# Optimization experiments

Hardware: AMD Instinct MI355X
Metric: run time of the kernel (lower is better)

The kernel has to match this reference:

```python
import jax, jax.numpy as jnp
from jax import lax

D_MODEL = 1024
BATCH = 8
SEQ = 2048
DEPTH = 2

HEAD_DIM = 64
DSA_HEADS = 4
DSA_TOPK = 256
IDX_HEADS = 8
IDX_DIM = 32
FOX_HEADS = 6
NSA_HEADS = 6
NSA_KV_GROUPS = 2
NSA_HPG = NSA_HEADS // NSA_KV_GROUPS
NSA_CMP_LEN = 32
NSA_CMP_STRIDE = 16
NSA_SEL_BLOCK = 64
NSA_SEL_N = 16
NSA_WINDOW = 512
NSA_Q_BLOCK = 64

Q_BLOCK = 128
ROPE_THETA = 10000.0
LN_EPS = 1e-5
ALPHA = (2.0 * DEPTH) ** 0.25
BETA = (8.0 * DEPTH) ** -0.25

DSA_W = DSA_HEADS * HEAD_DIM
FOX_W = FOX_HEADS * HEAD_DIM
NSA_W = NSA_HEADS * HEAD_DIM
NSA_KV_W = NSA_KV_GROUPS * HEAD_DIM
MIX_W = DSA_W + FOX_W + NSA_W

IN_SPLITS = (
    ("dsa_q", DSA_W), ("dsa_k", HEAD_DIM), ("dsa_v", HEAD_DIM),
    ("idx_q", IDX_HEADS * IDX_DIM), ("idx_k", IDX_DIM), ("idx_w", IDX_HEADS),
    ("fox_q", FOX_W), ("fox_k", FOX_W), ("fox_v", FOX_W), ("fox_f", FOX_HEADS),
    ("nsa_q", NSA_W),
    ("nsa_kc", NSA_KV_W), ("nsa_vc", NSA_KV_W),
    ("nsa_ks", NSA_KV_W), ("nsa_vs", NSA_KV_W),
    ("nsa_kw", NSA_KV_W), ("nsa_vw", NSA_KV_W),
    ("nsa_g", 3 * NSA_HEADS),
    ("gate", MIX_W),
)
IN_WIDTH = sum(w for _, w in IN_SPLITS)


def split_cols(h):
    out, off = {}, 0
    for name, w in IN_SPLITS:
        out[name] = h[..., off:off + w]
        off += w
    return out


def layer_norm(x, g, b):
    xf = x.astype(jnp.float32)
    mu = jnp.mean(xf, -1, keepdims=True)
    var = jnp.mean(jnp.square(xf - mu), -1, keepdims=True)
    return ((xf - mu) * lax.rsqrt(var + LN_EPS) * g + b).astype(x.dtype)


def rope(x, pos):
    half = x.shape[-1] // 2
    inv = ROPE_THETA ** (-jnp.arange(half, dtype=jnp.float32) / half)
    ang = pos.astype(jnp.float32)[:, None] * inv[None, :]
    cos = jnp.cos(ang)[:, None, :]
    sin = jnp.sin(ang)[:, None, :]
    x1, x2 = x[..., :half], x[..., half:]
    return jnp.concatenate([x1 * cos - x2 * sin, x1 * sin + x2 * cos], -1).astype(x.dtype)


def masked_softmax(s, mask):
    s = jnp.where(mask, s.astype(jnp.float32), -jnp.inf)
    m = jnp.max(s, -1, keepdims=True)
    m = jnp.where(jnp.isfinite(m), m, 0.0)
    e = jnp.where(mask, jnp.exp(s - m), 0.0)
    return e / jnp.maximum(jnp.sum(e, -1, keepdims=True), 1e-30)


def stack_blocks(out):
    nb, B, T, H, D = out.shape
    return out.transpose(1, 0, 2, 3, 4).reshape(B, nb * T, H, D)


def dsa_mixer(q, k, v, iq, ik, iw):
    B, S, H, D = q.shape
    topk = min(DSA_TOPK, S // 4)
    kpos = jnp.arange(S)
    scale = D ** -0.5
    gather = jax.vmap(lambda kb, ib: kb[ib])

    def block(i):
        t0 = i * Q_BLOCK
        tpos = t0 + jnp.arange(Q_BLOCK)
        qb = lax.dynamic_slice_in_dim(q, t0, Q_BLOCK, 1)
        iqb = lax.dynamic_slice_in_dim(iq, t0, Q_BLOCK, 1)
        iwb = lax.dynamic_slice_in_dim(iw, t0, Q_BLOCK, 1).astype(jnp.float32)
        isc = jnp.einsum("bthd,bsd->bths", iqb, ik).astype(jnp.float32)
        isc = jnp.einsum("bth,bths->bts", iwb, jax.nn.relu(isc))
        causal = kpos[None, :] <= tpos[:, None]
        isc = jnp.where(causal[None], isc, -jnp.inf)
        _, idx = lax.top_k(isc, topk)
        kg = gather(k, idx)
        vg = gather(v, idx)
        valid = idx <= tpos[None, :, None]
        s = jnp.einsum("bthd,btkd->bthk", qb, kg) * scale
        p = masked_softmax(s, valid[:, :, None, :])
        return jnp.einsum("bthk,btkd->bthd", p.astype(v.dtype), vg)

    return stack_blocks(lax.map(block, jnp.arange(S // Q_BLOCK)))


def fox_mixer(q, k, v, logf):
    B, S, H, D = q.shape
    cum = jnp.cumsum(logf.astype(jnp.float32), axis=1).transpose(0, 2, 1)
    kpos = jnp.arange(S)
    scale = D ** -0.5

    def block(i):
        t0 = i * Q_BLOCK
        tpos = t0 + jnp.arange(Q_BLOCK)
        qb = lax.dynamic_slice_in_dim(q, t0, Q_BLOCK, 1)
        cb = lax.dynamic_slice_in_dim(cum, t0, Q_BLOCK, 2)
        s = jnp.einsum("bthd,bshd->bhts", qb, k).astype(jnp.float32) * scale
        s = s + cb[:, :, :, None] - cum[:, :, None, :]
        causal = kpos[None, :] <= tpos[:, None]
        p = masked_softmax(s, causal)
        return jnp.einsum("bhts,bshd->bthd", p.astype(v.dtype), v)

    return stack_blocks(lax.map(block, jnp.arange(S // Q_BLOCK)))


def nsa_compress(kv, pe, w1, w2):
    B, S, G, D = kv.shape
    n_c = (S - NSA_CMP_LEN) // NSA_CMP_STRIDE + 1
    idx = jnp.arange(n_c)[:, None] * NSA_CMP_STRIDE + jnp.arange(NSA_CMP_LEN)[None, :]
    blocks = kv[:, idx] + pe[None, None, :, None, :]
    blocks = blocks.transpose(0, 1, 3, 2, 4).reshape(B, n_c, G, NSA_CMP_LEN * D)
    return jax.nn.silu(blocks @ w1) @ w2


def nsa_mixer(q, q_rot, kc, vc, ks, vs, kw, vw, gates):
    B, S, G, J, D = q.shape
    n_c = kc.shape[1]
    nsb = S // NSA_SEL_BLOCK
    n_sel = min(NSA_SEL_N, nsb)
    scale = D ** -0.5
    cstart = jnp.arange(n_c) * NSA_CMP_STRIDE
    cend = cstart + NSA_CMP_LEN - 1
    bstart = jnp.arange(nsb) * NSA_SEL_BLOCK
    overlap = ((cstart[:, None] < bstart[None, :] + NSA_SEL_BLOCK)
               & (cstart[:, None] + NSA_CMP_LEN > bstart[None, :])).astype(jnp.float32)
    ks_t = ks.transpose(0, 2, 1, 3)
    vs_t = vs.transpose(0, 2, 1, 3)
    pad = ((0, 0), (NSA_WINDOW, 0), (0, 0), (0, 0))
    kw_pad = jnp.pad(kw, pad)
    vw_pad = jnp.pad(vw, pad)
    gather = jax.vmap(jax.vmap(lambda kk, ii: kk[ii]))
    jb = jnp.arange(nsb)
    tok_off = jnp.arange(NSA_SEL_BLOCK)

    def block(i):
        T = NSA_Q_BLOCK
        t0 = i * T
        tpos = t0 + jnp.arange(T)
        qb = lax.dynamic_slice_in_dim(q, t0, T, 1)
        qrb = lax.dynamic_slice_in_dim(q_rot, t0, T, 1)
        gb = lax.dynamic_slice_in_dim(gates, t0, T, 1)
        s = jnp.einsum("btgjd,bcgd->bgjtc", qb, kc) * scale
        p_cmp = masked_softmax(s, cend[None, :] <= tpos[:, None])
        o_cmp = jnp.einsum("bgjtc,bcgd->btgjd", p_cmp.astype(vc.dtype), vc)
        score = jnp.einsum("bgjtc,cn->bgtn", p_cmp, overlap)
        cur = tpos // NSA_SEL_BLOCK
        forced = (jb[None, :] == 0) | (jb[None, :] == cur[:, None]) | (jb[None, :] == cur[:, None] - 1)
        future = bstart[None, :] > tpos[:, None]
        score = jnp.where(forced, jnp.inf, jnp.where(future, -jnp.inf, score))
        _, blk = lax.top_k(score, n_sel)
        tok = (blk[..., None] * NSA_SEL_BLOCK + tok_off).reshape(B, G, T, n_sel * NSA_SEL_BLOCK)
        kg = gather(ks_t, tok)
        vg = gather(vs_t, tok)
        s = jnp.einsum("btgjd,bgtnd->bgjtn", qrb, kg) * scale
        p = masked_softmax(s, (tok <= tpos[None, None, :, None])[:, :, None])
        o_slc = jnp.einsum("bgjtn,bgtnd->btgjd", p.astype(vs.dtype), vg)
        kwb = lax.dynamic_slice_in_dim(kw_pad, t0, NSA_WINDOW + T, 1)
        vwb = lax.dynamic_slice_in_dim(vw_pad, t0, NSA_WINDOW + T, 1)
        kpos = t0 - NSA_WINDOW + jnp.arange(NSA_WINDOW + T)
        wmask = ((kpos[None, :] <= tpos[:, None]) & (kpos[None, :] > tpos[:, None] - NSA_WINDOW)
                 & (kpos[None, :] >= 0))
        s = jnp.einsum("btgjd,bkgd->bgjtk", qrb, kwb) * scale
        p = masked_softmax(s, wmask)
        o_win = jnp.einsum("bgjtk,bkgd->btgjd", p.astype(vw.dtype), vwb)
        o = (gb[:, :, 0, :, :, None] * o_cmp + gb[:, :, 1, :, :, None] * o_slc
             + gb[:, :, 2, :, :, None] * o_win)
        return o.reshape(B, T, G * J, D)

    return stack_blocks(lax.map(block, jnp.arange(S // NSA_Q_BLOCK)))


def hybrid_layer(x, c, w_ada, b_ada, w_in, b_f, cmp_pe, cmp_w1, cmp_w2, w_out, ln_g, ln_b):
    B, S, _ = x.shape
    pos = jnp.arange(S)
    shift, scale, gate = jnp.split(c @ w_ada + b_ada, 3, axis=-1)
    u = x * (1.0 + scale[:, None, :]) + shift[:, None, :]
    h = split_cols(u @ w_in)

    dq = rope(h["dsa_q"].reshape(B, S, DSA_HEADS, HEAD_DIM), pos)
    dk = rope(h["dsa_k"][:, :, None, :], pos)[:, :, 0]
    iq = rope(h["idx_q"].reshape(B, S, IDX_HEADS, IDX_DIM), pos)
    ik = rope(h["idx_k"][:, :, None, :], pos)[:, :, 0]
    iw = h["idx_w"] * (IDX_HEADS ** -0.5)
    o_dsa = dsa_mixer(dq, dk, h["dsa_v"], iq, ik, iw)

    fq = h["fox_q"].reshape(B, S, FOX_HEADS, HEAD_DIM)
    fk = h["fox_k"].reshape(B, S, FOX_HEADS, HEAD_DIM)
    fv = h["fox_v"].reshape(B, S, FOX_HEADS, HEAD_DIM)
    logf = jax.nn.log_sigmoid(h["fox_f"].astype(jnp.float32) + b_f)
    o_fox = fox_mixer(fq, fk, fv, logf)

    kvs = lambda name: h[name].reshape(B, S, NSA_KV_GROUPS, HEAD_DIM)
    nq = h["nsa_q"].reshape(B, S, NSA_HEADS, HEAD_DIM)
    nq_rot = rope(nq, pos)
    kc = nsa_compress(kvs("nsa_kc"), cmp_pe[0], cmp_w1[0], cmp_w2[0])
    vc = nsa_compress(kvs("nsa_vc"), cmp_pe[1], cmp_w1[1], cmp_w2[1])
    ks = rope(kvs("nsa_ks"), pos)
    kw = rope(kvs("nsa_kw"), pos)
    gates = jax.nn.sigmoid(h["nsa_g"].reshape(B, S, 3, NSA_KV_GROUPS, NSA_HPG))
    grp = lambda t: t.reshape(B, S, NSA_KV_GROUPS, NSA_HPG, HEAD_DIM)
    o_nsa = nsa_mixer(grp(nq), grp(nq_rot), kc, vc, ks, kvs("nsa_vs"), kw, kvs("nsa_vw"), gates)

    mix = jnp.concatenate([o_dsa.reshape(B, S, DSA_W), o_fox.reshape(B, S, FOX_W),
                           o_nsa.reshape(B, S, NSA_W)], axis=-1)
    y = (mix * jax.nn.silu(h["gate"])) @ w_out
    return layer_norm(ALPHA * x + (1.0 + gate[:, None, :]) * y, ln_g, ln_b)


def setup_inputs(seed: int = 0) -> dict:
    key = jax.random.key(seed)
    ks = jax.random.split(key, 12)
    D = D_MODEL
    L = NSA_CMP_LEN
    nrm = lambda k, shape, s: jax.random.normal(k, shape, jnp.float32) * s
    return {
        "x": nrm(ks[0], (BATCH, SEQ, D), 1.0),
        "c": nrm(ks[1], (BATCH, D), 1.0),
        "w_ada": nrm(ks[2], (DEPTH, D, 3 * D), 0.1 * D ** -0.5),
        "b_ada": nrm(ks[3], (DEPTH, 3 * D), 0.01),
        "w_in": nrm(ks[4], (DEPTH, D, IN_WIDTH), D ** -0.5),
        "b_f": jax.random.uniform(ks[5], (DEPTH, FOX_HEADS), jnp.float32, 1.0, 4.0),
        "cmp_pe": nrm(ks[6], (DEPTH, 2, L, HEAD_DIM), 0.1),
        "cmp_w1": nrm(ks[7], (DEPTH, 2, L * HEAD_DIM, HEAD_DIM), (L * HEAD_DIM) ** -0.5),
        "cmp_w2": nrm(ks[8], (DEPTH, 2, HEAD_DIM, HEAD_DIM), HEAD_DIM ** -0.5),
        "w_out": nrm(ks[9], (DEPTH, MIX_W, D), BETA * MIX_W ** -0.5),
        "ln_g": 1.0 + nrm(ks[10], (DEPTH, D), 0.01),
        "ln_b": nrm(ks[11], (DEPTH, D), 0.01),
    }


def reference(x, c, w_ada, b_ada, w_in, b_f, cmp_pe, cmp_w1, cmp_w2, w_out, ln_g, ln_b):
    for l in range(DEPTH):
        x = hybrid_layer(x, c, w_ada[l], b_ada[l], w_in[l], b_f[l], cmp_pe[l], cmp_w1[l],
                         cmp_w2[l], w_out[l], ln_g[l], ln_b[l])
    return x
```

## Files before the change

kernel.hip:

```cpp
#include <hip/hip_runtime.h>
#include <hip/hip_cooperative_groups.h>
#include <stdint.h>
#include <stdio.h>
namespace cg = cooperative_groups;

#define DEV __device__ __forceinline__
typedef unsigned short bf16_t;
typedef short bf16x8 __attribute__((ext_vector_type(8)));
typedef short s16x4 __attribute__((ext_vector_type(4)));
typedef float f32x16 __attribute__((ext_vector_type(16)));
typedef float f32x4 __attribute__((ext_vector_type(4)));
typedef float f32x2 __attribute__((ext_vector_type(2)));
typedef unsigned u32x4 __attribute__((ext_vector_type(4)));
typedef unsigned u32x2 __attribute__((ext_vector_type(2)));
typedef short v4i16_t __attribute__((ext_vector_type(4)));
#define LDSAS __attribute__((address_space(3)))

constexpr int NB = 8, S = 2048, DM = 1024, NTOK = NB * S;
constexpr int HP = 4160, UP = 1088, WP = 1088, ZP = 1088, W1P = 2112;
constexpr int C_DSAQ = 0, C_DSAK = 256, C_DSAV = 320, C_IDXQ = 384, C_IDXK = 640, C_MISC = 672, C_FOXQ = 704, C_FOXK = 1088, C_FOXV = 1472,
              C_NSAQ = 1856, C_KC = 2240, C_VC = 2368, C_KS = 2496, C_VS = 2624, C_KW = 2752, C_VW = 2880, C_GATE = 3008;
constexpr float LOG2E = 1.4426950408889634f;
constexpr float QS = 0.125f * LOG2E;
constexpr float ALPHA = 1.4142135623730951f;
// ... 27 lines not shown
};

#define OPAQUE_V(x) asm volatile("" : "+v"(x))
#define CR(r) (((r) & 3) + 8 * ((r) >> 2))
DEV int crow(int r, int h) { return (r & 3) + 8 * (r >> 2) + 4 * h; }
typedef __bf16 bf16x2_t __attribute__((ext_vector_type(2)));
DEV unsigned cvt_pk(float lo, float hi) { const f32x2 v = {lo, hi}; return __builtin_bit_cast(unsigned, __builtin_convertvector(v, bf16x2_t)); }
DEV float bf_lo(unsigned v) { return __uint_as_float(v << 16); }
DEV float bf_hi(unsigned v) { return __uint_as_float(v & 0xffff0000u); }
DEV f32x16 mfma(bf16x8 a, bf16x8 b, f32x16 c) { return __builtin_amdgcn_mfma_f32_32x32x16_bf16(a, b, c, 0, 0, 0); }
DEV float fexp2(float x) { return __builtin_amdgcn_exp2f(x); }
DEV s16x4 vtr(const char* p) { return __builtin_bit_cast(s16x4, __builtin_amdgcn_ds_read_tr16_b64_v4i16((LDSAS v4i16_t*)p)); }
DEV bf16x8 cat4(s16x4 a, s16x4 b) { bf16x8 r; r[0] = a[0]; r[1] = a[1]; r[2] = a[2]; r[3] = a[3]; r[4] = b[0]; r[5] = b[1]; r[6] = b[2]; r[7] = b[3]; return r; }
DEV u32x4 pack8(const float* v) { u32x4 r; r.x = cvt_pk(v[0], v[1]); r.y = cvt_pk(v[2], v[3]); r.z = cvt_pk(v[4], v[5]); r.w = cvt_pk(v[6], v[7]); return r; }
DEV float sigmoidf_(float v) { return 1.0f / (1.0f + __expf(-v)); }

DEV void sincos_acc(float a, float& sn, float& cs) {
    const float q = rintf(a * 0.6366197723675814f);
    float y = fmaf(-q, 1.5703125f, a); y = fmaf(-q, 4.837512969970703125e-4f, y); y = fmaf(-q, 7.54978995489188216e-8f, y);
    const float z = y * y;
    const float sp = y + y * z * (-1.6666654611e-1f + z * (8.3321608736e-3f + z * (-1.9515295891e-4f)));
    const float cp = 1.0f + z * (-0.5f + z * (4.166664568298827e-2f + z * (-1.388731625493765e-3f + z * 2.443315711809948e-5f)));
    const int qi = ((int)q) & 3;
    sn = (qi == 0) ? sp : (qi == 1) ? cp : (qi == 2) ? -sp : -cp;
    cs = (qi == 0) ? cp : (qi == 1) ? -sp : (qi == 2) ? -cp : sp;
}

DEV int win_srccol(int n) {
    if (n < 672) return n;
    if (n < 704) { const int j = n - 672; return j < 8 ? 672 + j : (j < 14 ? 1832 + (j - 8) : 2990 + (j - 14)); }
    if (n < 1856) return 680 + (n - 704);
    if (n < 3008) return 1838 + (n - 1856);
    if (n < 4032) return n;
    return -1;
}
DEV void transpose_unit(const float* __restrict__ src, int ldsrc, bf16_t* __restrict__ dst, int ldd, int n0, int k0, bool winmap, char* smem) {
    float* t = (float*)smem;
    int tid_ = threadIdx.x; OPAQUE_V(tid_); const int tid = tid_;
    {
        const int nn = tid & 63, n = n0 + nn; const int sc = winmap ? win_srccol(n) : n;
#pragma unroll
        for (int i = 0; i < 16; ++i) { const int kk = (tid >> 6) + 4 * i; t[kk * 65 + nn] = sc >= 0 ? src[(size_t)(k0 + kk) * ldsrc + sc] : 0.f; }
    }
    __syncthreads();
    {
        const int nn = tid >> 2, kq = tid & 3; float v[16];
#pragma unroll
        for (int j = 0; j < 16; ++j) v[j] = t[(kq * 16 + j) * 65 + nn];
        u32x4* d = (u32x4*)(dst + (size_t)(n0 + nn) * ldd + k0 + kq * 16);
        d[0] = pack8(v); d[1] = pack8(v + 8);
    }
    __syncthreads();
}
DEV void mod_unit(const Params& p, int L, int cgi, char* smem) {
    float* cs = (float*)smem;
    float* red = (float*)(smem + 32768);
    int tid_ = threadIdx.x; OPAQUE_V(tid_); const int tid = tid_;
#pragma unroll
    for (int i = 0; i < 32; ++i) cs[tid + 256 * i] = p.c[tid + 256 * i];
    __syncthreads();
    const int cc = tid & 31, kk = tid >> 5, col = cgi * 32 + cc;
    float acc[8];
#pragma unroll
    for (int b = 0; b < 8; ++b) acc[b] = 0.f;
    const float* w = p.w_ada + ((size_t)L * 1024 + kk * 128) * 3072 + col;
#pragma unroll 8
    for (int k = 0; k < 128; ++k) {
        const float wv = w[(size_t)k * 3072];
#pragma unroll
        for (int b = 0; b < 8; ++b) acc[b] = fmaf(cs[b * 1024 + kk * 128 + k], wv, acc[b]);
    }
#pragma unroll
    for (int b = 0; b < 8; ++b) red[(kk * 8 + b) * 32 + cc] = acc[b];
    __syncthreads();
    {
        const int b = tid >> 5; float s = p.b_ada[L * 3072 + col];
#pragma unroll
        for (int k2 = 0; k2 < 8; ++k2) s += red[(k2 * 8 + b) * 32 + cc];
        ((float*)(p.ws + WS_MOD))[(L * 8 + b) * 3072 + col] = s;
    }
    __syncthreads();
}
DEV void phase_prep(const Params& p, char* smem) {
    constexpr int N_MOD = 192, N_TAB = 384, N_WIN = 1024;
    constexpr int TOT = N_MOD + N_TAB + N_WIN;
    for (int u = blockIdx.x; u < TOT; u += gridDim.x) {
        int v = u;
        if (v < N_MOD) { mod_unit(p, v / 96, v % 96, smem); continue; }
        v -= N_MOD;
        if (v < N_TAB) {
            int tx_ = threadIdx.x; OPAQUE_V(tx_); const int idx = v * 256 + tx_;
            if (idx < 65536) {
                const int pos = idx >> 5, i = idx & 31; const float inv = powf(10000.0f, -(float)i / 32.0f);
                float sn, cs; sincos_acc((float)pos * inv, sn, cs);
                ((f32x2*)(p.ws + WS_CS64))[idx] = (f32x2){cs, sn};
            } else {
                const int id2 = idx - 65536; const int pos = id2 >> 4, i = id2 & 15; const float inv = powf(10000.0f, -(float)i / 16.0f);
                float sn, cs; sincos_acc((float)pos * inv, sn, cs);
                ((f32x2*)(p.ws + WS_CS32))[id2] = (f32x2){cs, sn};
            }
            continue;
        }
        v -= N_TAB;
        { const int nt = v >> 4, kt = v & 15;
            transpose_unit(p.w_in, 4032, (bf16_t*)(p.ws + WS_WINT), WP, nt * 64, kt * 64, true, smem); }
    }
}
DEV void prep_late_unit(const Params& p, int v, char* smem) {
    if (v < 1024) { const int nt = v >> 4, kt = v & 15;
        transpose_unit(p.w_in + (size_t)1024 * 4032, 4032, (bf16_t*)(p.ws + WS_WINT) + (size_t)4096 * WP, WP, nt * 64, kt * 64, true, smem); return; }
    v -= 1024;
    if (v < 512) { const int L = v >> 8, r = v & 255, nt = r >> 4, kt = r & 15;
        transpose_unit(p.w_out + (size_t)L * 1024 * 1024, 1024, (bf16_t*)(p.ws + WS_WOUTT) + (size_t)L * 1024 * WP, WP, nt * 64, kt * 64, false, smem); return; }
    v -= 512;
    { const int lk = v >> 5, kt = v & 31;
        transpose_unit(p.cmp_w1 + (size_t)lk * 2048 * 64, 64, (bf16_t*)(p.ws + WS_W1T) + (size_t)lk * 64 * W1P, W1P, 0, kt * 64, false, smem); }
}
DEV void phase_u1(const Params& p, char* smem) {
    const float* mod = (const float*)(p.ws + WS_MOD);
    bf16_t* U = (bf16_t*)(p.ws + WS_U);
    for (int u0 = blockIdx.x; u0 < 2048 + 1664; u0 += gridDim.x) {
        if (u0 >= 2048) { prep_late_unit(p, u0 - 2048, smem); continue; }
        const int u = u0;
        int tx_ = threadIdx.x; OPAQUE_V(tx_);
#pragma unroll
        for (int i = 0; i < 4; ++i) {
            const int e = tx_ + 256 * i, row = 8 * u + (e >> 7), c8 = (e & 127) * 8, b = row >> 11;
            const f32x4* xp = (const f32x4*)(p.x + (size_t)row * 1024 + c8);
            const f32x4* sh = (const f32x4*)(mod + (size_t)b * 3072 + c8);
            const f32x4* sc = (const f32x4*)(mod + (size_t)b * 3072 + 1024 + c8);
            float v[8];
#pragma unroll
            for (int q = 0; q < 2; ++q) { const f32x4 xv = xp[q], s1 = sc[q], s0 = sh[q];
#pragma unroll
                for (int k = 0; k < 4; ++k) v[4 * q + k] = fmaf(xv[k], 1.0f + s1[k], s0[k]); }
            *(u32x4*)(U + (size_t)row * UP + c8) = pack8(v);
        }
    }
}

constexpr int KP = 72, CTP = 132;
constexpr int GST = 24576;
DEV void gemm_kloop(const bf16_t* __restrict__ X, int ldx, const bf16_t* __restrict__ W, int ldw, int K, int m0, int n0, char* smem, f32x16 (&acc)[2][4], int tid) {
    const int lane = tid & 63, w = __builtin_amdgcn_readfirstlane(tid >> 6), wm = w >> 1, wn = w & 1, r32 = lane & 31, h = lane >> 5;
    const bf16_t* xg[4]; const bf16_t* wg[2];
#pragma unroll
    for (int i = 0; i < 4; ++i) { const int row = 16 * (4 * w + i) + (lane >> 2), kc = (lane & 3) ^ ((row >> 2) & 3); xg[i] = X + (size_t)(m0 + row) * ldx + kc * 8; }
#pragma unroll
    for (int i = 0; i < 2; ++i) { const int row = 16 * (2 * w + i) + (lane >> 2), kc = (lane & 3) ^ ((row >> 2) & 3); wg[i] = W + (size_t)(n0 + row) * ldw + kc * 8; }
#define GEMM_STAGE(kt, stb) do { \
        _Pragma("unroll") for (int i = 0; i < 4; ++i) __builtin_amdgcn_global_load_lds((const unsigned*)(xg[i] + (kt) * 32), (LDSAS unsigned*)(smem + (stb) + (4 * w + i) * 1024), 16, 0, 0); \
        _Pragma("unroll") for (int i = 0; i < 2; ++i) __builtin_amdgcn_global_load_lds((const unsigned*)(wg[i] + (kt) * 32), (LDSAS unsigned*)(smem + (stb) + 16384 + (2 * w + i) * 1024), 16, 0, 0); } while (0)
#pragma unroll
    for (int i = 0; i < 2; ++i)
#pragma unroll
        for (int j = 0; j < 4; ++j)
#pragma unroll
            for (int r = 0; r < 16; ++r) acc[i][j][r] = 0.f;
    const int nk = K / 32;
    int offA[2], offB[4];
#pragma unroll
    for (int i = 0; i < 2; ++i) { const int ra = wm * 64 + 32 * i + r32; offA[i] = 16384 + ra * 64 + ((h ^ ((ra >> 2) & 3)) << 4); }
#pragma unroll
    for (int j = 0; j < 4; ++j) { const int rb = wn * 128 + 32 * j + r32; offB[j] = rb * 64 + ((h ^ ((rb >> 2) & 3)) << 4); }
    GEMM_STAGE(0, 0); GEMM_STAGE(1, GST);
    int cur = 0, nxt = 2 * GST;
    for (int kt = 0; kt < nk; ++kt) {
        if (kt + 1 < nk) asm volatile("s_waitcnt vmcnt(6)" ::: "memory");
        else asm volatile("s_waitcnt vmcnt(0)" ::: "memory");
        __builtin_amdgcn_s_barrier();
        asm volatile("" ::: "memory");
        const char* st = smem + cur;
        bf16x8 a0[2], b0[4], a1[2], b1[4];
#pragma unroll
        for (int i = 0; i < 2; ++i) a0[i] = *(const bf16x8*)(st + offA[i]);
#pragma unroll
        for (int j = 0; j < 4; ++j) b0[j] = *(const bf16x8*)(st + offB[j]);
#pragma unroll
        for (int i = 0; i < 2; ++i) a1[i] = *(const bf16x8*)(st + (offA[i] ^ 32));
#pragma unroll
        for (int j = 0; j < 4; ++j) b1[j] = *(const bf16x8*)(st + (offB[j] ^ 32));
        __builtin_amdgcn_sched_barrier(0);
        const bool more = kt + 2 < nk;
        if (more) {
#pragma unroll
            for (int i = 0; i < 3; ++i) __builtin_amdgcn_global_load_lds((const unsigned*)(xg[i] + (kt + 2) * 32), (LDSAS unsigned*)(smem + nxt + (4 * w + i) * 1024), 16, 0, 0);
        }
        __builtin_amdgcn_sched_barrier(0);
#pragma unroll
        for (int i = 0; i < 2; ++i)
#pragma unroll
            for (int j = 0; j < 4; ++j) acc[i][j] = mfma(a0[i], b0[j], acc[i][j]);
        __builtin_amdgcn_sched_barrier(0);
        if (more) {
            __builtin_amdgcn_global_load_lds((const unsigned*)(xg[3] + (kt + 2) * 32), (LDSAS unsigned*)(smem + nxt + (4 * w + 3) * 1024), 16, 0, 0);
#pragma unroll
            for (int i = 0; i < 2; ++i) __builtin_amdgcn_global_load_lds((const unsigned*)(wg[i] + (kt + 2) * 32), (LDSAS unsigned*)(smem + nxt + 16384 + (2 * w + i) * 1024), 16, 0, 0);
        }
        __builtin_amdgcn_sched_barrier(0);
#pragma unroll
        for (int i = 0; i < 2; ++i)
#pragma unroll
            for (int j = 0; j < 4; ++j) acc[i][j] = mfma(a1[i], b1[j], acc[i][j]);
        nxt = cur; cur = cur == 2 * GST ? 0 : cur + GST;
    }
#undef GEMM_STAGE
    __syncthreads();
}

constexpr int CSP = 136;
DEV float silu_fast(float a) { return a * __builtin_amdgcn_rcpf(1.0f + fexp2(-LOG2E * a)); }
DEV void cs_store4(bf16_t* Cs, int row, int col, float a, float b, float c, float d) { u32x2 v; v.x = cvt_pk(a, b); v.y = cvt_pk(c, d); *(u32x2*)(Cs + row * CSP + col) = v; }
DEV void cs_flush(const bf16_t* Cs, bf16_t* dst, size_t ldd, int tid) {
#pragma unroll
    for (int it = 0; it < 16; ++it) { const int row = (tid >> 4) + 16 * it, ch = tid & 15;
        *(u32x4*)(dst + (size_t)row * ldd + ch * 8) = *(const u32x4*)(Cs + row * CSP + ch * 8); }
}
DEV void phase_gemm_in(const Params& p, int L, char* smem) {
    const bf16_t* U = (const bf16_t*)(p.ws + WS_U);
    const bf16_t* W = (const bf16_t*)(p.ws + WS_WINT) + (size_t)L * 4096 * WP;
    bf16_t* H = (bf16_t*)(p.ws + WS_H);
    bf16_t* Cs = (bf16_t*)smem;
    const int VGRID_ = gridDim.x;
    for (int u = blockIdx.x; u < 2048; u += gridDim.x) {
        int tid_ = threadIdx.x; OPAQUE_V(tid_); const int tid = tid_;
        const int lane = tid & 63, w = __builtin_amdgcn_readfirstlane(tid >> 6), wm = w >> 1, wn = w & 1, r32 = lane & 31, h = lane >> 5;
        const int mt = u >> 5, nt = ((u & 31) + 8 * (u / (int)VGRID_)) & 31, m0 = mt * 256, c64 = 2 * nt + wm;
        f32x16 acc[2][4];
        gemm_kloop(U, UP, W, WP, 1024, m0, nt * 128, smem, acc, tid);
        const bool is_rope64 = c64 <= 4 || (c64 >= 29 && c64 <= 34) || c64 == 39 || c64 == 40 || c64 == 43 || c64 == 44;
        const bool is_nsaq = c64 >= 29 && c64 <= 34;
#pragma unroll
        for (int j = 0; j < 4; ++j) {
            const int trow = 128 * wn + 32 * j + r32, token = m0 + trow, pos = token & 2047;
            f32x16& A0 = acc[0][j]; f32x16& A1 = acc[1][j];
            if (is_rope64) {
                if (is_nsaq) {
#pragma unroll
                    for (int r = 0; r < 16; ++r) { A0[r] *= QS; A1[r] *= QS; }
                } else {
                    const float sc = c64 <= 3 ? QS : 1.0f;
                    const f32x2* ct = (const f32x2*)(p.ws + WS_CS64) + pos * 32 + 4 * h;
#pragma unroll
                    for (int a = 0; a < 4; ++a) {
                        const f32x4 c01 = *(const f32x4*)(ct + 8 * a), c23 = *(const f32x4*)(ct + 8 * a + 2);
                        const float cs_[4] = {c01[0], c01[2], c23[0], c23[2]}, sn_[4] = {c01[1], c01[3], c23[1], c23[3]};
#pragma unroll
                        for (int k = 0; k < 4; ++k) { const float x1 = A0[4 * a + k], x2 = A1[4 * a + k];
                            A0[4 * a + k] = (x1 * cs_[k] - x2 * sn_[k]) * sc; A1[4 * a + k] = (x1 * sn_[k] + x2 * cs_[k]) * sc; }
                    }
                }
            } else if ((c64 >= 6 && c64 <= 10)) {
                const f32x2* ct = (const f32x2*)(p.ws + WS_CS32) + pos * 16 + 4 * h;
#pragma unroll
                for (int a = 0; a < 2; ++a) {
                    const f32x4 c01 = *(const f32x4*)(ct + 8 * a), c23 = *(const f32x4*)(ct + 8 * a + 2);
                    const float cs_[4] = {c01[0], c01[2], c23[0], c23[2]}, sn_[4] = {c01[1], c01[3], c23[1], c23[3]};
#pragma unroll
                    for (int k = 0; k < 4; ++k) {
                        { const float x1 = A0[4 * a + k], x2 = A0[4 * (a + 2) + k]; A0[4 * a + k] = x1 * cs_[k] - x2 * sn_[k]; A0[4 * (a + 2) + k] = x1 * sn_[k] + x2 * cs_[k]; }
                        if (c64 != 10) { const float x1 = A1[4 * a + k], x2 = A1[4 * (a + 2) + k]; A1[4 * a + k] = x1 * cs_[k] - x2 * sn_[k]; A1[4 * (a + 2) + k] = x1 * sn_[k] + x2 * cs_[k]; }
                    }
                }
                if (c64 == 10) {
                    const int b = token >> 11;
                    float* iw = (float*)(p.ws + WS_IW) + (size_t)token * 8 + 4 * h;
                    *(f32x4*)iw = (f32x4){A1[0], A1[1], A1[2], A1[3]} * 0.35355339059327373f;
                    float* lf = (float*)(p.ws + WS_LOGF) + (size_t)b * 6 * 2048 + pos; float* gs = (float*)(p.ws + WS_GSIG) + (size_t)token * 20;
#pragma unroll
                    for (int a = 1; a < 4; ++a)
#pragma unroll
                        for (int k = 0; k < 4; ++k) {
                            const int f = 8 * a + k;
                            const float v = A1[4 * a + k];
                            if (a == 1) {
                                if (h == 0 || k < 2) { const int e = 4 * h + k; const float x = v + p.b_f[L * 6 + e]; lf[(size_t)e * 2048] = fminf(x, 0.f) - 0.6931471805599453f * __builtin_amdgcn_logf(1.0f + fexp2(-LOG2E * fabsf(x))); }
                                else gs[k - 2] = __builtin_amdgcn_rcpf(1.0f + fexp2(-LOG2E * v));
                            } else gs[f + 4 * h - 14] = __builtin_amdgcn_rcpf(1.0f + fexp2(-LOG2E * v));
                        }
                }
            } else {
                const bool isq = (c64 >= 11 && c64 <= 16), silu = c64 >= 47;
#pragma unroll
                for (int r = 0; r < 16; ++r) {
                    if (silu) { A0[r] = silu_fast(A0[r]); A1[r] = silu_fast(A1[r]); }
                    else if (isq) { A0[r] *= QS; A1[r] *= QS; }
                }
            }
#pragma unroll
            for (int a = 0; a < 4; ++a) {
                cs_store4(Cs, trow, 64 * wm + 8 * a + 4 * h, A0[4 * a], A0[4 * a + 1], A0[4 * a + 2], A0[4 * a + 3]);
                cs_store4(Cs, trow, 64 * wm + 32 + 8 * a + 4 * h, A1[4 * a], A1[4 * a + 1], A1[4 * a + 2], A1[4 * a + 3]);
            }
        }
        __syncthreads();
        cs_flush(Cs, H + (size_t)m0 * HP + nt * 128, HP, tid);
        if (nt >= 14 && nt <= 17) {
            __syncthreads();
            if (is_nsaq) {
#pragma unroll
                for (int j = 0; j < 4; ++j) { const int trow = 128 * wn + 32 * j + r32, pos = (m0 + trow) & 2047;
                    const f32x16& A0 = acc[0][j]; const f32x16& A1 = acc[1][j];
                    const f32x2* ct = (const f32x2*)(p.ws + WS_CS64) + pos * 32 + 4 * h;
#pragma unroll
                    for (int a = 0; a < 4; ++a) {
                        const f32x4 c01 = *(const f32x4*)(ct + 8 * a), c23 = *(const f32x4*)(ct + 8 * a + 2);
                        const float cs_[4] = {c01[0], c01[2], c23[0], c23[2]}, sn_[4] = {c01[1], c01[3], c23[1], c23[3]};
                        float o1[4], o2[4];
#pragma unroll
                        for (int k = 0; k < 4; ++k) { const float x1 = A0[4 * a + k], x2 = A1[4 * a + k]; o1[k] = x1 * cs_[k] - x2 * sn_[k]; o2[k] = x1 * sn_[k] + x2 * cs_[k]; }
                        cs_store4(Cs, trow, 64 * wm + 8 * a + 4 * h, o1[0], o1[1], o1[2], o1[3]);
                        cs_store4(Cs, trow, 64 * wm + 32 + 8 * a + 4 * h, o2[0], o2[1], o2[2], o2[3]);
                    } }
            }
            __syncthreads();
            bf16_t* QR = (bf16_t*)(p.ws + WS_QROT);
#pragma unroll
            for (int it = 0; it < 16; ++it) { const int row = (tid >> 4) + 16 * it, ch = tid & 15; const int cc = 2 * nt + (ch >> 3);
                if (cc >= 29 && cc <= 34) *(u32x4*)(QR + (size_t)(m0 + row) * 384 + (cc - 29) * 64 + (ch & 7) * 8) = *(const u32x4*)(Cs + row * CSP + ch * 8); }
        }
        __syncthreads();
    }
}
DEV void phase_out(const Params& p, int L, char* smem) {
    const bf16_t* A = (const bf16_t*)(p.ws + WS_MIX);
    const bf16_t* W = (const bf16_t*)(p.ws + WS_WOUTT) + (size_t)L * 1024 * WP;
    bf16_t* Z = (bf16_t*)(p.ws + WS_H);
    const float* mod = (const float*)(p.ws + WS_MOD) + (size_t)L * 8 * 3072;
    bf16_t* Cs = (bf16_t*)smem;
    for (int u = blockIdx.x; u < 512; u += gridDim.x) {
        int tid_ = threadIdx.x; OPAQUE_V(tid_); const int tid = tid_;
        const int lane = tid & 63, w = __builtin_amdgcn_readfirstlane(tid >> 6), wm = w >> 1, wn = w & 1, r32 = lane & 31, h = lane >> 5;
        const int mt = u >> 3, nt = u & 7, m0 = mt * 256, n0 = nt * 128, b = m0 >> 11;
        f32x16 acc[2][4];
        gemm_kloop(A, UP, W, WP, 1024, m0, n0, smem, acc, tid);
        f32x4 g1[2][4];
#pragma unroll
        for (int i = 0; i < 2; ++i)
#pragma unroll
            for (int a = 0; a < 4; ++a) g1[i][a] = *(const f32x4*)(mod + (size_t)b * 3072 + 2048 + n0 + 64 * wm + 32 * i + 8 * a + 4 * h) + 1.0f;
#pragma unroll
        for (int j = 0; j < 4; ++j) { const int trow = 128 * wn + 32 * j + r32;
#pragma unroll
            for (int i = 0; i < 2; ++i)
#pragma unroll
                for (int a = 0; a < 4; ++a) cs_store4(Cs, trow, 64 * wm + 32 * i + 8 * a + 4 * h, acc[i][j][4 * a] * g1[i][a][0], acc[i][j][4 * a + 1] * g1[i][a][1], acc[i][j][4 * a + 2] * g1[i][a][2], acc[i][j][4 * a + 3] * g1[i][a][3]);
        }
        __syncthreads();
        cs_flush(Cs, Z + (size_t)m0 * ZP + n0, ZP, tid);
        __syncthreads();
    }
}
DEV void phase_ln(const Params& p, int L) {
    const bf16_t* Z = (const bf16_t*)(p.ws + WS_H);
    const float* xin = L == 0 ? p.x : p.out;
    const float* mod = (const float*)(p.ws + WS_MOD) + (size_t)8 * 3072;
    bf16_t* U = (bf16_t*)(p.ws + WS_U);
    for (int u = blockIdx.x; u < 1024; u += gridDim.x) {
        int tx_ = threadIdx.x; OPAQUE_V(tx_);
        const int lane = tx_ & 63, w = __builtin_amdgcn_readfirstlane(tx_ >> 6);
        for (int rr = 0; rr < 4; ++rr) {
            const int row = u * 16 + w * 4 + rr, b = row >> 11;
            f32x4 v[4]; float s = 0.f;
#pragma unroll
            for (int i = 0; i < 4; ++i) { const f32x4 xv = *(const f32x4*)(xin + (size_t)row * 1024 + 256 * i + 4 * lane);
                const u32x2 zz = *(const u32x2*)(Z + (size_t)row * ZP + 256 * i + 4 * lane);
                v[i] = (f32x4){bf_lo(zz.x), bf_hi(zz.x), bf_lo(zz.y), bf_hi(zz.y)} + ALPHA * xv; s += (v[i][0] + v[i][1]) + (v[i][2] + v[i][3]); }
#pragma unroll
            for (int o = 32; o >= 1; o >>= 1) s += __shfl_xor(s, o);
            const float mean = s * (1.0f / 1024.0f); float q = 0.f;
#pragma unroll
            for (int i = 0; i < 4; ++i)
#pragma unroll
                for (int k = 0; k < 4; ++k) { const float d = v[i][k] - mean; q = fmaf(d, d, q); }
#pragma unroll
            for (int o = 32; o >= 1; o >>= 1) q += __shfl_xor(q, o);
            const float rstd = rsqrtf(q * (1.0f / 1024.0f) + 1e-5f);
#pragma unroll
            for (int i = 0; i < 4; ++i) {
                const int col = 256 * i + 4 * lane;
                const f32x4 g = *(const f32x4*)(p.ln_g + L * 1024 + col), bb = *(const f32x4*)(p.ln_b + L * 1024 + col);
                f32x4 o;
#pragma unroll
                for (int k = 0; k < 4; ++k) o[k] = (v[i][k] - mean) * rstd * g[k] + bb[k];
                *(f32x4*)(p.out + (size_t)row * 1024 + col) = o;
                if (L == 0) {
                    const f32x4 sh = *(const f32x4*)(mod + (size_t)b * 3072 + col), sc = *(const f32x4*)(mod + (size_t)b * 3072 + 1024 + col);
                    u32x2 pk; pk.x = cvt_pk(fmaf(o[0], 1.0f + sc[0], sh[0]), fmaf(o[1], 1.0f + sc[1], sh[1])); pk.y = cvt_pk(fmaf(o[2], 1.0f + sc[2], sh[2]), fmaf(o[3], 1.0f + sc[3], sh[3]));
                    *(u32x2*)(U + (size_t)row * UP + col) = pk;
                }
            }
        }
    }
// ... 218 lines not shown
#ifndef DSA_PROBE_STG
#define DSA_PROBE_STG 0
#endif
#ifndef DSA_REP_IDX
#define DSA_REP_IDX 1
#endif
DEV unsigned ford(float f) { const unsigned u = __float_as_uint(f); return u ^ ((u >> 31) ? 0xffffffffu : 0x80000000u); }
constexpr int TK_NB = 256;
DEV unsigned funord(unsigned k) { return k ^ ((k >> 31) ? 0x80000000u : 0xffffffffu); }
template <int STG>
DEV void topk_row(const float* sc, int n, unsigned* bmrow, unsigned* hist  , int lane) {
    const int nch = (n + 63) >> 6;
    if (n <= 256) {
        if (lane < 32) { const int lo = 64 * lane; unsigned long long msk = 0ull;
            if (lo < n) { const int c = n - lo; msk = c >= 64 ? ~0ull : ((1ull << c) - 1ull); }
            bmrow[2 * lane] = (unsigned)msk; bmrow[2 * lane + 1] = (unsigned)(msk >> 32); }
        return;
    }
    const float PINF = __builtin_huge_valf();
    float v[32]; float vmax = NEG_INF, vmin = PINF;
#pragma unroll
    for (int i = 0; i < 32; ++i) {
        v[i] = NEG_INF;
        if (i < nch) { v[i] = sc[64 * i + lane]; vmax = fmaxf(vmax, v[i]);
            if (i < nch - 1) vmin = fminf(vmin, v[i]); else vmin = fminf(vmin, v[i] == NEG_INF ? PINF : v[i]); }
    }
#pragma unroll
    for (int o = 32; o >= 1; o >>= 1) { vmax = fmaxf(vmax, __shfl_xor(vmax, o)); vmin = fminf(vmin, __shfl_xor(vmin, o)); }
    if (STG <= 1) { if (lane == 0) bmrow[0] = __float_as_uint(vmax + vmin); return; }
    float Tf; bool tiecut = false; int need_eq = 0;
    if (!(vmax > vmin)) { Tf = vmax; tiecut = true; }
    else {
        const float scale = (float)(TK_NB - 1) / (vmax - vmin);
        int bn[32];
#pragma unroll
        for (int q = 0; q < TK_NB / 64; ++q) hist[64 * q + lane] = 0u;
        __builtin_amdgcn_wave_barrier();
#pragma unroll
        for (int i = 0; i < 32; ++i) { bn[i] = TK_NB - 1;
            if (i < nch) { int b = (int)((vmax - v[i]) * scale); b = b > TK_NB - 1 ? TK_NB - 1 : b; bn[i] = b; atomicAdd(&hist[b], 1u); } }
        __builtin_amdgcn_wave_barrier();
        if (STG <= 2) { if (lane == 0) bmrow[0] = hist[3] + bn[7]; return; }
        unsigned hb[4]; unsigned sl = 0u;
#pragma unroll
        for (int q = 0; q < 4; ++q) { hb[q] = hist[4 * lane + q]; sl += hb[q]; }
        unsigned pre = sl;
#pragma unroll
        for (int o = 1; o < 64; o <<= 1) { const unsigned t = __shfl_up(pre, o); if (lane >= o) pre += t; }
        const unsigned long long ge = __ballot(pre >= 256u);
        const int Ls = __ffsll((long long)ge) - 1;
        int bstar = 4 * lane; unsigned abv = pre - sl;
        { unsigned cum = pre - sl; bool found = false;
#pragma unroll
          for (int q = 0; q < 4; ++q) { if (!found && cum + hb[q] >= 256u) { bstar = 4 * lane + q; abv = cum; found = true; } cum += hb[q]; } }
        bstar = __shfl(bstar, Ls); abv = __shfl(abv, Ls);
        const int need = 256 - (int)abv;
        const unsigned cntb = hist[bstar];
        __builtin_amdgcn_wave_barrier();
        if (STG <= 3) { if (lane == 0) bmrow[0] = cntb + need; return; }
        unsigned T;
        if (cntb > (unsigned)TK_NB) {
            T = 0u;
            for (int bit = 31; bit >= 0; --bit) {
                const unsigned cand = T | (1u << bit); int cnt = 0;
#pragma unroll
                for (int i = 0; i < 32; ++i) if (i < nch) cnt += __popcll(__ballot(ford(v[i]) >= cand));
                if (cnt >= 256) T = cand;
            }
            tiecut = true;
        } else {
            int base = 0;
            const unsigned long long lt = (1ull << lane) - 1ull;
#pragma unroll
            for (int i = 0; i < 32; ++i) if (i < nch) {
                const bool isb = bn[i] == bstar;
                const unsigned long long bal = __ballot(isb);
                if (bal) { if (isb) hist[base + __popcll(bal & lt)] = ford(v[i]); base += __popcll(bal); }
            }
            __builtin_amdgcn_wave_barrier();
            unsigned c[TK_NB / 64];
#pragma unroll
            for (int q = 0; q < TK_NB / 64; ++q) c[q] = (64 * q + lane < (int)cntb) ? hist[64 * q + lane] : 0u;
            const int ncq = ((int)cntb + 63) >> 6;
            T = 0u;
            for (int bit = 31; bit >= 0; --bit) {
                const unsigned cand = T | (1u << bit); int cnt = 0;
#pragma unroll
                for (int q = 0; q < TK_NB / 64; ++q) if (q < ncq) cnt += __popcll(__ballot(c[q] >= cand));
                if (cnt >= need) T = cand;
            }
            int cgt = 0, ceq = 0;
#pragma unroll
            for (int q = 0; q < TK_NB / 64; ++q) if (q < ncq) { cgt += __popcll(__ballot(c[q] > T)); ceq += __popcll(__ballot(c[q] == T)); }
            need_eq = need - cgt;
            tiecut = ceq != need_eq;
            __builtin_amdgcn_wave_barrier();
        }
        Tf = __uint_as_float(funord(T));
    }
    if (STG <= 4) { if (lane == 0) bmrow[0] = __float_as_uint(Tf) + (tiecut ? 1 : 0); return; }
    if (!tiecut) {
#pragma unroll
        for (int i = 0; i < 32; ++i) { unsigned long long sm = 0ull; if (i < nch) sm = __ballot(v[i] >= Tf);
            bmrow[2 * i] = (unsigned)sm; bmrow[2 * i + 1] = (unsigned)(sm >> 32); }
    } else {
        int ngt = 0;
#pragma unroll
        for (int i = 0; i < 32; ++i) if (i < nch) ngt += __popcll(__ballot(v[i] > Tf));
        const int need = 256 - ngt; int running = 0;
        const unsigned long long lt = (1ull << lane) - 1ull;
#pragma unroll
        for (int i = 0; i < 32; ++i) {
            unsigned long long sm = 0ull;
            if (i < nch) {
                const bool eq = v[i] == Tf; const unsigned long long bal = __ballot(eq);
                const int pre = running + __popcll(bal & lt);
                const bool sel = (v[i] > Tf) || (eq && pre < need);
                running += __popcll(bal);
                sm = __ballot(sel);
            }
            bmrow[2 * i] = (unsigned)sm; bmrow[2 * i + 1] = (unsigned)(sm >> 32);
        }
    }
}
DEV void dsa_index_unit(const Params& p, int b, int sb8, char* smem) {
    float* sc = (float*)smem;
    unsigned* hist = (unsigned*)(smem + 65536) + __builtin_amdgcn_readfirstlane(threadIdx.x >> 6) * TK_NB;
    int tid_ = threadIdx.x; OPAQUE_V(tid_); const int tid = tid_, lane = tid & 63, w = __builtin_amdgcn_readfirstlane(tid >> 6), r32 = lane & 31, h = lane >> 5;
    const bf16_t* H = (const bf16_t*)(p.ws + WS_H) + (size_t)b * S * HP;
    const float* IW = (const float*)(p.ws + WS_IW) + (size_t)b * S * 8;
    unsigned* BM = (unsigned*)(p.ws + WS_BM) + (size_t)b * S * 64;
    {
        const int ts = 8 * sb8, nkeys = ts + 8, nkt = ((nkeys + 63) >> 6) << 1;
        const int tl = 2 * ((r32 >> 2) & 1) + (r32 >> 4), head = ((r32 >> 3) & 1) * 4 + (r32 & 3);
        bf16x8 af[2][2]; f32x4 wv[2][4];
#pragma unroll
        for (int mt = 0; mt < 2; ++mt) {
#pragma unroll
            for (int ks = 0; ks < 2; ++ks) af[mt][ks] = *(const bf16x8*)(H + (size_t)(ts + 4 * mt + tl) * HP + C_IDXQ + 32 * head + 16 * ks + 8 * h);
#pragma unroll
            for (int a = 0; a < 4; ++a) wv[mt][a] = *(const f32x4*)(IW + (size_t)(ts + 4 * mt + 2 * h + (a >> 1)) * 8 + (a & 1) * 4);
        }
        bf16x8 bfn[2];
        if (w < nkt) {
#pragma unroll
            for (int ks = 0; ks < 2; ++ks) bfn[ks] = *(const bf16x8*)(H + (size_t)(32 * w + r32) * HP + C_IDXK + 16 * ks + 8 * h); }
        for (int kt = w; kt < nkt; kt += 4) {
            const int key = 32 * kt + r32;
            bf16x8 bf[2]; bf[0] = bfn[0]; bf[1] = bfn[1];
            if (kt + 4 < nkt) {
#pragma unroll
                for (int ks = 0; ks < 2; ++ks) bfn[ks] = *(const bf16x8*)(H + (size_t)(key + 128) * HP + C_IDXK + 16 * ks + 8 * h); }
#pragma unroll
            for (int mt = 0; mt < 2; ++mt) {
                f32x16 acc;
#pragma unroll
                for (int r = 0; r < 16; ++r) acc[r] = 0.f;
                acc = mfma(af[mt][0], bf[0], acc); acc = mfma(af[mt][1], bf[1], acc);
                float sA = 0.f, sB = 0.f;
#pragma unroll
                for (int a = 0; a < 2; ++a)
#pragma unroll
                    for (int k = 0; k < 4; ++k) { sA = fmaf(wv[mt][a][k], fmaxf(acc[4 * a + k], 0.f), sA); sB = fmaf(wv[mt][a + 2][k], fmaxf(acc[4 * (a + 2) + k], 0.f), sB); }
                const int rowA = 4 * mt + 2 * h, tokA = ts + rowA;
                sc[rowA * 2048 + key] = key <= tokA ? sA + 0.0f : NEG_INF;
                sc[(rowA + 1) * 2048 + key] = key <= tokA + 1 ? sB + 0.0f : NEG_INF;
            }
        }
        __syncthreads();
#pragma unroll 1
        for (int rr = 0; rr < 2; ++rr) { const int row = 2 * w + rr; topk_row<9>(sc + row * 2048, ts + row + 1, BM + (size_t)(ts + row) * 64, hist, lane); }
        __syncthreads();
    }
}
DEV void dsa_attn_unit(const Params& p, int b, int qb, char* smem) {
    char* ksm = smem; char* vsm = smem + KT_BYTES;
    unsigned* bm = (unsigned*)(smem + KT_BYTES + VT_BYTES);
    int tid_ = threadIdx.x; OPAQUE_V(tid_); const int tid = tid_, lane = tid & 63, w = __builtin_amdgcn_readfirstlane(tid >> 6), r32 = lane & 31, h = lane >> 5;
    const int t0 = qb * 32;
    const bf16_t* H = (const bf16_t*)(p.ws + WS_H) + (size_t)b * S * HP;
    {
        const unsigned* BM = (const unsigned*)(p.ws + WS_BM) + ((size_t)b * S + t0) * 64;
#pragma unroll
        for (int i = 0; i < 8; ++i) { const int e = tid + 256 * i; bm[(e >> 6) * BMP + (e & 63)] = BM[e]; }
    }
    const int tq = t0 + r32;
// ... 406 lines not shown
```

Measured before the change: 1.337 ms.

## Compute RoPE sin/cos inline and add rank-based top-k threshold path

Drops the precomputed RoPE cos/sin table from the prep phase and instead computes each angle inline in the input-GEMM epilogue with hardware fract/sin/cos intrinsics. This removes table construction and the per-element table loads, but adds transcendental ALU work per element and uses lower-accuracy hardware sin/cos. The top-k threshold search gets a fast path for bins holding at most 64 candidates, which finds the threshold by direct rank counting via readlane instead of a 32-step bitwise ballot search. The bitmask-write loop now skips out-of-range chunks instead of writing zero masks.

```diff
diff --git a/kernel.hip b/kernel.hip
--- a/kernel.hip
+++ b/kernel.hip
@@ -133,7 +133,7 @@
     __syncthreads();
 }
 DEV void phase_prep(const Params& p, char* smem) {
-    constexpr int N_MOD = 192, N_TAB = 384, N_WIN = 1024;
+    constexpr int N_MOD = 192, N_TAB = 0, N_WIN = 1024;
     constexpr int TOT = N_MOD + N_TAB + N_WIN;
     for (int u = blockIdx.x; u < TOT; u += gridDim.x) {
         int v = u;
@@ -267,6 +267,8 @@
     for (int it = 0; it < 16; ++it) { const int row = (tid >> 4) + 16 * it, ch = tid & 15;
         *(u32x4*)(dst + (size_t)row * ldd + ch * 8) = *(const u32x4*)(Cs + row * CSP + ch * 8); }
 }
+DEV float irev(int i, float c) { return fexp2(-(float)i * c) * 0.15915494309189535f; }
+DEV void rope_sc(float rev, float& sn, float& cs) { const float f = __builtin_amdgcn_fractf(rev); sn = __builtin_amdgcn_sinf(f); cs = __builtin_amdgcn_cosf(f); }
 DEV void phase_gemm_in(const Params& p, int L, char* smem) {
     const bf16_t* U = (const bf16_t*)(p.ws + WS_U);
     const bf16_t* W = (const bf16_t*)(p.ws + WS_WINT) + (size_t)L * 4096 * WP;
@@ -290,29 +292,24 @@
 #pragma unroll
                     for (int r = 0; r < 16; ++r) { A0[r] *= QS; A1[r] *= QS; }
                 } else {
-                    const float sc = c64 <= 3 ? QS : 1.0f;
-                    const f32x2* ct = (const f32x2*)(p.ws + WS_CS64) + pos * 32 + 4 * h;
-#pragma unroll
-                    for (int a = 0; a < 4; ++a) {
-                        const f32x4 c01 = *(const f32x4*)(ct + 8 * a), c23 = *(const f32x4*)(ct + 8 * a + 2);
-                        const float cs_[4] = {c01[0], c01[2], c23[0], c23[2]}, sn_[4] = {c01[1], c01[3], c23[1], c23[3]};
-#pragma unroll
-                        for (int k = 0; k < 4; ++k) { const float x1 = A0[4 * a + k], x2 = A1[4 * a + k];
-                            A0[4 * a + k] = (x1 * cs_[k] - x2 * sn_[k]) * sc; A1[4 * a + k] = (x1 * sn_[k] + x2 * cs_[k]) * sc; }
-                    }
+                    const float sc = c64 <= 3 ? QS : 1.0f, posf = (float)pos;
+#pragma unroll
+                    for (int a = 0; a < 4; ++a)
+#pragma unroll
+                        for (int k = 0; k < 4; ++k) { float sn_, cs_; rope_sc(posf * irev(8 * a + 4 * h + k, 13.287712379549449f / 32.0f), sn_, cs_);
+                            const float x1 = A0[4 * a + k], x2 = A1[4 * a + k];
+                            A0[4 * a + k] = (x1 * cs_ - x2 * sn_) * sc; A1[4 * a + k] = (x1 * sn_ + x2 * cs_) * sc; }
                 }
             } else if ((c64 >= 6 && c64 <= 10)) {
-                const f32x2* ct = (const f32x2*)(p.ws + WS_CS32) + pos * 16 + 4 * h;
-#pragma unroll
-                for (int a = 0; a < 2; ++a) {
-                    const f32x4 c01 = *(const f32x4*)(ct + 8 * a), c23 = *(const f32x4*)(ct + 8 * a + 2);
-                    const float cs_[4] = {c01[0], c01[2], c23[0], c23[2]}, sn_[4] = {c01[1], c01[3], c23[1], c23[3]};
+                const float posf = (float)pos;
+#pragma unroll
+                for (int a = 0; a < 2; ++a)
 #pragma unroll
                     for (int k = 0; k < 4; ++k) {
-                        { const float x1 = A0[4 * a + k], x2 = A0[4 * (a + 2) + k]; A0[4 * a + k] = x1 * cs_[k] - x2 * sn_[k]; A0[4 * (a + 2) + k] = x1 * sn_[k] + x2 * cs_[k]; }
-                        if (c64 != 10) { const float x1 = A1[4 * a + k], x2 = A1[4 * (a + 2) + k]; A1[4 * a + k] = x1 * cs_[k] - x2 * sn_[k]; A1[4 * (a + 2) + k] = x1 * sn_[k] + x2 * cs_[k]; }
+                        float sn_, cs_; rope_sc(posf * irev(8 * a + 4 * h + k, 13.287712379549449f / 16.0f), sn_, cs_);
+                        { const float x1 = A0[4 * a + k], x2 = A0[4 * (a + 2) + k]; A0[4 * a + k] = x1 * cs_ - x2 * sn_; A0[4 * (a + 2) + k] = x1 * sn_ + x2 * cs_; }
+                        if (c64 != 10) { const float x1 = A1[4 * a + k], x2 = A1[4 * (a + 2) + k]; A1[4 * a + k] = x1 * cs_ - x2 * sn_; A1[4 * (a + 2) + k] = x1 * sn_ + x2 * cs_; }
                     }
-                }
                 if (c64 == 10) {
                     const int b = token >> 11;
                     float* iw = (float*)(p.ws + WS_IW) + (size_t)token * 8 + 4 * h;
@@ -352,14 +349,13 @@
 #pragma unroll
                 for (int j = 0; j < 4; ++j) { const int trow = 128 * wn + 32 * j + r32, pos = (m0 + trow) & 2047;
                     const f32x16& A0 = acc[0][j]; const f32x16& A1 = acc[1][j];
-                    const f32x2* ct = (const f32x2*)(p.ws + WS_CS64) + pos * 32 + 4 * h;
+                    const float posf = (float)pos;
 #pragma unroll
                     for (int a = 0; a < 4; ++a) {
-                        const f32x4 c01 = *(const f32x4*)(ct + 8 * a), c23 = *(const f32x4*)(ct + 8 * a + 2);
-                        const float cs_[4] = {c01[0], c01[2], c23[0], c23[2]}, sn_[4] = {c01[1], c01[3], c23[1], c23[3]};
                         float o1[4], o2[4];
 #pragma unroll
-                        for (int k = 0; k < 4; ++k) { const float x1 = A0[4 * a + k], x2 = A1[4 * a + k]; o1[k] = x1 * cs_[k] - x2 * sn_[k]; o2[k] = x1 * sn_[k] + x2 * cs_[k]; }
+                        for (int k = 0; k < 4; ++k) { float sn_, cs_; rope_sc(posf * irev(8 * a + 4 * h + k, 13.287712379549449f / 32.0f), sn_, cs_);
+                            const float x1 = A0[4 * a + k], x2 = A1[4 * a + k]; o1[k] = x1 * cs_ - x2 * sn_; o2[k] = x1 * sn_ + x2 * cs_; }
                         cs_store4(Cs, trow, 64 * wm + 8 * a + 4 * h, o1[0], o1[1], o1[2], o1[3]);
                         cs_store4(Cs, trow, 64 * wm + 32 + 8 * a + 4 * h, o2[0], o2[1], o2[2], o2[3]);
                     } }
@@ -744,16 +740,25 @@
 #pragma unroll
             for (int q = 0; q < TK_NB / 64; ++q) c[q] = (64 * q + lane < (int)cntb) ? hist[64 * q + lane] : 0u;
             const int ncq = ((int)cntb + 63) >> 6;
-            T = 0u;
-            for (int bit = 31; bit >= 0; --bit) {
-                const unsigned cand = T | (1u << bit); int cnt = 0;
-#pragma unroll
-                for (int q = 0; q < TK_NB / 64; ++q) if (q < ncq) cnt += __popcll(__ballot(c[q] >= cand));
-                if (cnt >= need) T = cand;
-            }
             int cgt = 0, ceq = 0;
-#pragma unroll
-            for (int q = 0; q < TK_NB / 64; ++q) if (q < ncq) { cgt += __popcll(__ballot(c[q] > T)); ceq += __popcll(__ballot(c[q] == T)); }
+            if (cntb <= 64u) {
+                const unsigned mine = c[0]; int gt = 0, ge = 0;
+                for (int jq = 0; jq < (int)cntb; ++jq) { const unsigned cj = (unsigned)__builtin_amdgcn_readlane((int)mine, jq); gt += cj > mine ? 1 : 0; ge += cj >= mine ? 1 : 0; }
+                const unsigned long long hit = __ballot(lane < (int)cntb && gt < need && need <= ge);
+                const int src = __ffsll((long long)hit) - 1;
+                T = (unsigned)__builtin_amdgcn_readlane((int)mine, src);
+                cgt = __builtin_amdgcn_readlane(gt, src); ceq = __builtin_amdgcn_readlane(ge, src) - cgt;
+            } else {
+                T = 0u;
+                for (int bit = 31; bit >= 0; --bit) {
+                    const unsigned cand = T | (1u << bit); int cnt = 0;
+#pragma unroll
+                    for (int q = 0; q < TK_NB / 64; ++q) if (q < ncq) cnt += __popcll(__ballot(c[q] >= cand));
+                    if (cnt >= need) T = cand;
+                }
+#pragma unroll
+                for (int q = 0; q < TK_NB / 64; ++q) if (q < ncq) { cgt += __popcll(__ballot(c[q] > T)); ceq += __popcll(__ballot(c[q] == T)); }
+            }
             need_eq = need - cgt;
             tiecut = ceq != need_eq;
             __builtin_amdgcn_wave_barrier();
@@ -763,7 +768,7 @@
     if (STG <= 4) { if (lane == 0) bmrow[0] = __float_as_uint(Tf) + (tiecut ? 1 : 0); return; }
     if (!tiecut) {
 #pragma unroll
-        for (int i = 0; i < 32; ++i) { unsigned long long sm = 0ull; if (i < nch) sm = __ballot(v[i] >= Tf);
+        for (int i = 0; i < 32; ++i) if (i < nch) { const unsigned long long sm = __ballot(v[i] >= Tf);
             bmrow[2 * i] = (unsigned)sm; bmrow[2 * i + 1] = (unsigned)(sm >> 32); }
     } else {
         int ngt = 0;
```

Result: faster. 1.288 ms (-3.6%).
